# Optimization experiments

Hardware: AMD Instinct MI355X
Metric: run time of the kernel (lower is better)

## Reference

```python
import functools
import math
import jax
import jax.numpy as jnp
from jax import lax
import numpy as np

D_MODEL = 1024
BATCH = 4
SEQ = 4096
DEPTH = 2
DEC_BATCH = 32
DEC_SEQ = 64
PAST_LEN = 1024

CHUNK = 64
HEAD_DIM = 64
A_HEADS = 8
A_PAST_CHUNKS = 8
A_REL_CLIP = 128
B_HEADS = 8
C_HEADS = 4
C_VDIM = 2 * HEAD_DIM
T5_BUCKETS = 32
T5_MAX_DIST = 128
D_FF = 2816
CONV_W = 3
N_BRANCH = 3
A_W = A_HEADS * HEAD_DIM
B_W = B_HEADS * HEAD_DIM
C_QK_W = C_HEADS * 2 * HEAD_DIM
C_V_W = C_HEADS * C_VDIM
BRANCH_W = A_W
IN_SPLITS = (A_W, A_W, A_W, B_W, B_W, B_W, C_QK_W, C_QK_W, C_V_W, N_BRANCH * D_MODEL)
IN_COLS = sum(IN_SPLITS)
QBLK = 128
EPS = 1e-6
NEG_INF = -1e30


def rmsnorm(x, g):
    xf = x.astype(jnp.float32)
    y = xf * lax.rsqrt(jnp.mean(xf * xf, axis=-1, keepdims=True) + EPS)
    return (y * g.astype(jnp.float32)).astype(x.dtype)


def t5_bucket(rel):
    half = T5_BUCKETS // 2
    max_exact = half // 2
    ret = jnp.where(rel > 0, half, 0)
    n = jnp.abs(rel)
    nf = jnp.maximum(n, 1).astype(jnp.float32)
    large = max_exact + (jnp.log(nf / max_exact) / math.log(T5_MAX_DIST / max_exact) * (half - max_exact)).astype(jnp.int32)
    large = jnp.minimum(large, half - 1)
    return ret + jnp.where(n < max_exact, n, large)


def t5_bucket_bias(q_pos, k_pos, table):
    b = table[t5_bucket(k_pos[None, :] - q_pos[:, None])]
    return jnp.moveaxis(b, -1, 0).astype(jnp.float32)


def clipped_rel_bias(rel, table):
    b = table[jnp.clip(rel, -A_REL_CLIP, A_REL_CLIP) + A_REL_CLIP]
    return jnp.moveaxis(b, -1, 0).astype(jnp.float32)


def mixer_inputs(xn, w_in):
    b, t = xn.shape[0], xn.shape[1]
    p = jnp.einsum('btd,dc->btc', xn, w_in)
    offs = np.cumsum((0,) + IN_SPLITS)
    parts = [p[..., int(offs[i]):int(offs[i + 1])] for i in range(len(IN_SPLITS))]
    qa, ka, va, qb, kb, vb, qc, kc, vc, gate_pre = parts
    return (qa.reshape(b, t, A_HEADS, HEAD_DIM), ka.reshape(b, t, A_HEADS, HEAD_DIM),
            va.reshape(b, t, A_HEADS, HEAD_DIM),
            qb.reshape(b, t, B_HEADS, HEAD_DIM), kb.reshape(b, t, B_HEADS, HEAD_DIM),
            vb.reshape(b, t, B_HEADS, HEAD_DIM),
            qc.reshape(b, t, C_HEADS, 2, HEAD_DIM), kc.reshape(b, t, C_HEADS, 2, HEAD_DIM),
            vc.reshape(b, t, C_HEADS, C_VDIM), gate_pre)


def band_attention_prompt(q, k, v, rel_table):
    b, s, h, d = q.shape
    nc = s // CHUNK
    nb = A_PAST_CHUNKS + 1
    qc = q.reshape(b, nc, CHUNK, h, d)
    pad = ((0, 0), (A_PAST_CHUNKS, 0), (0, 0), (0, 0), (0, 0))
    kp = jnp.pad(k.reshape(b, nc, CHUNK, h, d), pad)
    vp = jnp.pad(v.reshape(b, nc, CHUNK, h, d), pad)
    idx = jnp.arange(nc)[:, None] + jnp.arange(nb)[None, :]
    kband = kp[:, idx].reshape(b, nc, nb * CHUNK, h, d)
    vband = vp[:, idx].reshape(b, nc, nb * CHUNK, h, d)
    i = jnp.arange(CHUNK)
    j = jnp.arange(nb)
    k_off = ((j[:, None] - A_PAST_CHUNKS) * CHUNK + i[None, :]).reshape(-1)
    bias = clipped_rel_bias(i[:, None] - k_off[None, :], rel_table)
    valid = jnp.repeat(idx >= A_PAST_CHUNKS, CHUNK, axis=1)
    logits = jnp.einsum('bnqhd,bnkhd->bhnqk', qc, kband).astype(jnp.float32) * (HEAD_DIM ** -0.5)
    logits = logits + bias[None, :, None]
    logits = jnp.where(valid[None, None, :, None, :], logits, NEG_INF)
    p = jax.nn.softmax(logits, axis=-1)
    o = jnp.einsum('bhnqk,bnkhd->bnqhd', p.astype(v.dtype), vband)
    return o.reshape(b, s, h * d)


def band_attention_sample(q, k_new, v_new, k_cache, v_cache, rel_table, past):
    b, t = q.shape[0], q.shape[1]
    keep = k_cache.shape[1]
    keys = jnp.concatenate([k_cache, k_new], axis=1)
    vals = jnp.concatenate([v_cache, v_new], axis=1)
    q_pos = past + jnp.arange(t, dtype=jnp.int32)
    k_pos = past - keep + jnp.arange(keep + t, dtype=jnp.int32)
    bias = clipped_rel_bias(q_pos[:, None] - k_pos[None, :], rel_table)
    logits = jnp.einsum('bqhd,bkhd->bhqk', q, keys).astype(jnp.float32) * (HEAD_DIM ** -0.5) + bias[None]
    p = jax.nn.softmax(logits, axis=-1)
    o = jnp.einsum('bhqk,bkhd->bqhd', p.astype(vals.dtype), vals).reshape(b, t, -1)
    return o, keys[:, t:], vals[:, t:]


def stick_breaking_block(q, k, v, q_pos, k_pos):
    z = jnp.einsum('bqhd,bkhd->bhqk', q, k).astype(jnp.float32) * (HEAD_DIM ** -0.5)
    mask = (k_pos[None, :] < q_pos[:, None])[None, None]
    log_keep = jnp.where(mask, jax.nn.log_sigmoid(-z), 0.0)
    rc = lax.cumsum(log_keep, axis=3, reverse=True)
    after = jnp.concatenate([rc[..., 1:], jnp.zeros_like(rc[..., :1])], axis=-1)
    w = jnp.where(mask, jnp.exp(jax.nn.log_sigmoid(z) + after), 0.0)
    return jnp.einsum('bhqk,bkhd->bqhd', w.astype(v.dtype), v)


def diff_lambda(lam_params, layer_idx):
    lam_init = 0.8 - 0.6 * math.exp(-0.3 * layer_idx)
    lp = lam_params.astype(jnp.float32)
    lam = jnp.exp(jnp.sum(lp[0] * lp[1])) - jnp.exp(jnp.sum(lp[2] * lp[3])) + lam_init
    return lam, lam_init


def diff_attention_block(q, k, v, q_pos, k_pos, t5_table, lam, sub_gain, sub_scale):
    logits = jnp.einsum('bqhmd,bkhmd->bhmqk', q, k).astype(jnp.float32) * (HEAD_DIM ** -0.5)
    logits = logits + t5_bucket_bias(q_pos, k_pos, t5_table)[None, :, None]
    mask = (k_pos[None, :] // CHUNK) <= (q_pos[:, None] // CHUNK)
    logits = jnp.where(mask[None, None, None], logits, NEG_INF)
    p = jax.nn.softmax(logits, axis=-1)
    w = p[:, :, 0] - lam * p[:, :, 1]
    o = jnp.einsum('bhqk,bkhe->bqhe', w.astype(v.dtype), v)
    return rmsnorm(o, sub_gain) * sub_scale


def sweep_query_blocks(block_fn, q, k, v):
    b, s = q.shape[0], q.shape[1]
    nblk = s // QBLK
    q_blocks = jnp.moveaxis(q.reshape((b, nblk, QBLK) + q.shape[2:]), 1, 0)
    q_pos = jnp.arange(s, dtype=jnp.int32).reshape(nblk, QBLK)
    k_pos = jnp.arange(s, dtype=jnp.int32)
    out = lax.map(lambda qp: block_fn(qp[0], k, v, qp[1], k_pos), (q_blocks, q_pos))
    return jnp.moveaxis(out, 0, 1).reshape(b, s, -1)


def merge_branches(o_a, o_b, o_c, gate_pre, b_gate, w_branch, w_out):
    g = jax.nn.sigmoid(gate_pre.reshape(gate_pre.shape[:-1] + (N_BRANCH, D_MODEL)) + b_gate)
    h = (g[..., 0, :] * (o_a @ w_branch[0]) + g[..., 1, :] * (o_b @ w_branch[1])
         + g[..., 2, :] * (o_c @ w_branch[2]))
    return h @ w_out


def conv_ffn(xn, w_up, conv_w, conv_b, w_down, conv_state):
    gu = xn @ w_up
    g, u = gu[..., :D_FF], gu[..., D_FF:]
    t = g.shape[1]
    gp = jnp.concatenate([conv_state.astype(g.dtype), g], axis=1)
    c = conv_b + conv_w[0] * gp[:, 0:t]
    for kk in range(1, CONV_W):
        c = c + conv_w[kk] * gp[:, kk:kk + t]
    h = jax.nn.gelu(c) * u
    return h @ w_down, gp[:, gp.shape[1] - (CONV_W - 1):]


def trunk(x, caches, norm_mix, w_in, b_gate, a_rel_bias, t5_bias, c_lambda, c_subln,
          w_branch, w_out, norm_ffn, w_up, conv_w, conv_b, w_down, norm_final):
    b, t = x.shape[0], x.shape[1]
    new_states = [[] for _ in range(7)]
    for l in range(DEPTH):
        xn = rmsnorm(x, norm_mix[l])
        qa, ka, va, qb, kb, vb, qc, kc, vc, gate_pre = mixer_inputs(xn, w_in[l])
        lam, lam_init = diff_lambda(c_lambda[l], l)
        diff_fn = functools.partial(diff_attention_block, t5_table=t5_bias, lam=lam,
                                    sub_gain=c_subln[l], sub_scale=1.0 - lam_init)
        if caches is None:
            o_a = band_attention_prompt(qa, ka, va, a_rel_bias[l])
            o_b = sweep_query_blocks(stick_breaking_block, qb, kb, vb)
            o_c = sweep_query_blocks(diff_fn, qc, kc, vc)
            a_keep = min(A_PAST_CHUNKS * CHUNK, t)
            st_a_k, st_a_v = ka[:, t - a_keep:], va[:, t - a_keep:]
            conv_state = jnp.zeros((b, CONV_W - 1, D_FF), x.dtype)
        else:
            cache_a_k, cache_a_v, cache_b_k, cache_b_v, cache_c_k, cache_c_v, state_conv = caches
            past = cache_b_k.shape[2]
            q_pos = past + jnp.arange(t, dtype=jnp.int32)
            k_pos = jnp.arange(past + t, dtype=jnp.int32)
            o_a, st_a_k, st_a_v = band_attention_sample(qa, ka, va, cache_a_k[l], cache_a_v[l],
                                                        a_rel_bias[l], past)
            o_b = stick_breaking_block(qb, jnp.concatenate([cache_b_k[l], kb], axis=1),
                                       jnp.concatenate([cache_b_v[l], vb], axis=1),
                                       q_pos, k_pos).reshape(b, t, -1)
            o_c = diff_fn(qc, jnp.concatenate([cache_c_k[l], kc], axis=1),
                          jnp.concatenate([cache_c_v[l], vc], axis=1), q_pos, k_pos).reshape(b, t, -1)
            conv_state = state_conv[l]
        x = x + merge_branches(o_a, o_b, o_c, gate_pre, b_gate[l], w_branch[l], w_out[l])
        f, st_conv = conv_ffn(rmsnorm(x, norm_ffn[l]), w_up[l], conv_w[l], conv_b[l], w_down[l], conv_state)
        x = x + f
        for lst, s in zip(new_states, (st_a_k, st_a_v, kb, vb, kc, vc, st_conv)):
            lst.append(s)
    y = rmsnorm(x, norm_final)
    return y, tuple(jnp.stack(s, axis=0) for s in new_states)


def setup_inputs(seed: int = 0) -> dict:
    key = jax.random.key(seed)
    ks = jax.random.split(key, 24)
    a_len = min(A_PAST_CHUNKS * CHUNK, PAST_LEN)

    def nrm(k, shape, scale):
        return jax.random.normal(k, shape, jnp.float32) * scale

    return {
        'x_prompt': nrm(ks[0], (BATCH, SEQ, D_MODEL), 1.0),
        'x_sample': nrm(ks[1], (DEC_BATCH, DEC_SEQ, D_MODEL), 1.0),
        'cache_a_k': nrm(ks[2], (DEPTH, DEC_BATCH, a_len, A_HEADS, HEAD_DIM), 1.0),
        'cache_a_v': nrm(ks[3], (DEPTH, DEC_BATCH, a_len, A_HEADS, HEAD_DIM), 1.0),
        'cache_b_k': nrm(ks[4], (DEPTH, DEC_BATCH, PAST_LEN, B_HEADS, HEAD_DIM), 1.0),
        'cache_b_v': nrm(ks[5], (DEPTH, DEC_BATCH, PAST_LEN, B_HEADS, HEAD_DIM), 1.0),
        'cache_c_k': nrm(ks[6], (DEPTH, DEC_BATCH, PAST_LEN, C_HEADS, 2, HEAD_DIM), 1.0),
        'cache_c_v': nrm(ks[7], (DEPTH, DEC_BATCH, PAST_LEN, C_HEADS, C_VDIM), 1.0),
        'state_ffn_conv': nrm(ks[8], (DEPTH, DEC_BATCH, CONV_W - 1, D_FF), 1.0),
        'norm_mix': 1.0 + nrm(ks[9], (DEPTH, D_MODEL), 0.01),
        'w_in': nrm(ks[10], (DEPTH, D_MODEL, IN_COLS), D_MODEL ** -0.5),
        'b_gate': nrm(ks[11], (DEPTH, N_BRANCH, D_MODEL), 0.1),
        'a_rel_bias': nrm(ks[12], (DEPTH, 2 * A_REL_CLIP + 1, A_HEADS), 0.5),
        't5_bias': nrm(ks[13], (T5_BUCKETS, C_HEADS), 0.5),
        'c_lambda': nrm(ks[14], (DEPTH, 4, HEAD_DIM), 0.1),
# ... rest of the reference not shown
```

## Files before the change

kernel.hip:

```cpp
#include <hip/hip_runtime.h>
#include <hip/hip_cooperative_groups.h>
#include <cstdio>
#include <cstdint>
namespace cg = cooperative_groups;

#define DI __device__ __forceinline__
#define LAS __attribute__((address_space(3)))
typedef unsigned short bf16_t;
typedef short bf16x8 __attribute__((ext_vector_type(8)));
typedef short s16x4 __attribute__((ext_vector_type(4)));
typedef float f32x2 __attribute__((ext_vector_type(2)));
typedef float f32x4 __attribute__((ext_vector_type(4)));
typedef float f32x8 __attribute__((ext_vector_type(8)));
typedef float f32x16 __attribute__((ext_vector_type(16)));
typedef unsigned u32x2 __attribute__((ext_vector_type(2)));
typedef unsigned u32x4 __attribute__((ext_vector_type(4)));
typedef __bf16 bfv4 __attribute__((ext_vector_type(4)));
typedef __bf16 bfv8 __attribute__((ext_vector_type(8)));

constexpr int D = 1024, SEQ = 4096, NB = 4, TOKP = NB * SEQ, DB = 32, DSEQ = 64, TOKS = DB * DSEQ, TOK = TOKP + TOKS;
constexpr int PAST = 1024, ALEN = 512, INC = 7680, DFF = 2816, NLAYER = 2;
constexpr int QKVW = 4608, GATEW = 3072, OW = 1536;
constexpr float EPS = 1e-6f, LOG2E = 1.4426950408889634f;

// ... 34 lines not shown
DI float bflo(unsigned w) { return __uint_as_float(w << 16); }
DI float bfhi(unsigned w) { return __uint_as_float(w & 0xffff0000u); }
DI float wave_sum(float v) {
#pragma unroll
  for (int o = 1; o < 64; o <<= 1) v += __shfl_xor(v, o);
  return v;
}
DI float fast_rcp(float x) { return __builtin_amdgcn_rcpf(x); }
DI float fast_exp2(float x) { return __builtin_amdgcn_exp2f(x); }
DI float fast_log2(float x) { return __builtin_amdgcn_logf(x); }

DI LAS unsigned char* opaque_lds(LAS unsigned char* p) { unsigned v = (unsigned)(__UINTPTR_TYPE__)p; asm volatile("" : "+s"(v)); return (LAS unsigned char*)(__UINTPTR_TYPE__)v; }

struct Params {
  const float* x_prompt; const float* x_sample;
  const float* cache_a_k; const float* cache_a_v; const float* cache_b_k; const float* cache_b_v; const float* cache_c_k; const float* cache_c_v;
  const float* state_conv; const float* norm_mix; const float* w_in; const float* b_gate; const float* a_rel_bias; const float* t5_bias;
  const float* c_lambda; const float* c_subln; const float* w_branch; const float* w_out; const float* norm_ffn; const float* w_up;
  const float* conv_w; const float* conv_b; const float* w_down; const float* norm_final;
  float* out; unsigned char* ws;
  int ph_lo, ph_hi;
};

DI void p0_transpose_item(const float* W, int N, const float* kscale, bf16_t* WT, int dst_ld, int dst_col, LAS float* scr, int item, int lane) {
  const int nblk = N / 32, kb = item / nblk, nb = item % nblk, k0 = 64 * kb, n0 = 32 * nb;
  float wv[32];
#pragma unroll
  for (int i = 0; i < 32; ++i) wv[i] = __builtin_nontemporal_load(&W[(size_t)(k0 + 2 * i + (lane >> 5)) * N + n0 + (lane & 31)]);
#pragma unroll
  for (int i = 0; i < 32; ++i) { const int kk = 2 * i + (lane >> 5); float v = wv[i]; if (kscale) v *= kscale[k0 + kk]; scr[kk * 33 + (lane & 31)] = v; }
  asm volatile("s_waitcnt lgkmcnt(0)" ::: "memory");
  const int c = lane & 7;
#pragma unroll
  for (int j = 0; j < 4; ++j) { const int n = (lane >> 3) + 8 * j; const LAS float* s = scr + (8 * c) * 33 + n;
    f32x4 a = {s[0 * 33], s[1 * 33], s[2 * 33], s[3 * 33]}, b = {s[4 * 33], s[5 * 33], s[6 * 33], s[7 * 33]};
    *(u32x4*)(WT + (size_t)(n0 + n) * dst_ld + dst_col + k0 + 8 * c) = pack8(a, b); }
  asm volatile("s_waitcnt lgkmcnt(0)" ::: "memory");
}

DI int t5_bucket_of(int rel) {
  const int n = rel < 0 ? -rel : rel; int f;
  if (n < 8) f = n; else if (n < 12) f = 8; else if (n < 16) f = 9; else if (n < 23) f = 10; else if (n < 32) f = 11; else if (n < 46) f = 12; else if (n < 64) f = 13; else if (n < 91) f = 14; else f = 15;
  return (rel > 0 ? 16 : 0) + f;
}

constexpr int I_IN = (D / 64) * (INC / 32), I_BR = (512 / 64) * (D / 32), I_OUT = (D / 64) * (D / 32), I_UP = (D / 64) * (2 * DFF / 32), I_DN = (DFF / 64) * (D / 32);
constexpr int PER_LAYER = I_IN + 3 * I_BR + I_OUT + I_UP + I_DN;
constexpr int LATE_ITEMS = I_IN + 3 * I_BR + I_OUT, LATE3 = 2048, LATE4 = 1024, LATE6 = LATE_ITEMS - LATE3 - LATE4;
DI void p0_weight_item(const Params& p, int it, LAS float* scr, int lane) {
  const int l = it / PER_LAYER; int r = it % PER_LAYER;
  if (r < I_IN) { p0_transpose_item(p.w_in + (size_t)l * D * INC, INC, p.norm_mix + l * D, (bf16_t*)(p.ws + WS_WIN) + (size_t)l * INC * D, D, 0, scr, r, lane); return; } r -= I_IN;
  if (r < 3 * I_BR) { const int n = r / I_BR; p0_transpose_item(p.w_branch + ((size_t)l * 3 + n) * 512 * D, D, nullptr, (bf16_t*)(p.ws + WS_WBR) + (size_t)l * D * OW, OW, 512 * n, scr, r % I_BR, lane); return; } r -= 3 * I_BR;
  if (r < I_OUT) { p0_transpose_item(p.w_out + (size_t)l * D * D, D, nullptr, (bf16_t*)(p.ws + WS_WOUT) + (size_t)l * D * D, D, 0, scr, r, lane); return; } r -= I_OUT;
  if (r < I_UP) { p0_transpose_item(p.w_up + (size_t)l * D * 2 * DFF, 2 * DFF, p.norm_ffn + l * D, (bf16_t*)(p.ws + WS_WUP) + (size_t)l * 2 * DFF * D, D, 0, scr, r, lane); return; } r -= I_UP;
  p0_transpose_item(p.w_down + (size_t)l * DFF * D, D, nullptr, (bf16_t*)(p.ws + WS_WDN) + (size_t)l * D * DFF, DFF, 0, scr, r, lane);
}
DI void late_transposes(const Params& p, LAS unsigned char* lds_in, int first, int count, int w_block, int n_blocks) {
  LAS unsigned char* lds = opaque_lds(lds_in);
  int tid_ = threadIdx.x; asm volatile("" : "+v"(tid_));
  const int lane = tid_ & 63, wave = tid_ >> 6;
  LAS float* scr = (LAS float*)(lds + wave * 8448);
  for (int j = w_block * 8 + wave; j < count; j += n_blocks * 8) p0_weight_item(p, PER_LAYER + first + j, scr, lane);
}
DI void p0_prologue(const Params& p, LAS unsigned char* lds_in) {
  LAS unsigned char* lds = opaque_lds(lds_in);
  int tid_ = threadIdx.x; asm volatile("" : "+v"(tid_));
  const int tid = tid_, lane = tid & 63, wave = tid >> 6;
  const int gw = blockIdx.x * 8 + wave, NGW = gridDim.x * 8;
  unsigned* ctl = (unsigned*)(p.ws + WS_CTL);
  if (blockIdx.x == 0) {
    if (tid < 4) ctl[CW_QUEUE + 64 * tid] = 0u;
    if (wave == 1) {
      for (int l = 0; l < NLAYER; ++l) { const float* lp = p.c_lambda + l * 256; const float a = wave_sum(lp[lane] * lp[64 + lane]), b = wave_sum(lp[128 + lane] * lp[192 + lane]);
        const float lam_init = 0.8f - 0.6f * expf(-0.3f * (float)l);
        if (lane == 0) ((float*)ctl)[CW_LAM + l] = expf(a) - expf(b) + lam_init; }
    }
    for (int i = tid; i < 4 * 192; i += NTHREADS) { const int h = i / 192, idx = i % 192; int rel = idx - 127; if (rel > 63) rel = 63;
      ((float*)ctl)[CW_T5 + i] = p.t5_bias[t5_bucket_of(rel) * 4 + h] - p.t5_bias[15 * 4 + h]; }
  }
  LAS float* scr = (LAS float*)(lds + wave * 8448);
  for (int j = gw; j < NLAYER * PER_LAYER - LATE_ITEMS; j += NGW) p0_weight_item(p, j < PER_LAYER ? j : j + LATE_ITEMS, scr, lane);
  bf16_t* XB = (bf16_t*)(p.ws + WS_XB); float* SS = (float*)(p.ws + WS_SS);
#pragma unroll 3
  for (int m = gw; m < TOK; m += NGW) {
    const float* src = m < TOKP ? p.x_prompt + (size_t)m * D : p.x_sample + (size_t)(m - TOKP) * D;
    float s = 0.f;
#pragma unroll
    for (int j = 0; j < 4; ++j) { const f32x4 v = __builtin_nontemporal_load(&((const f32x4*)src)[lane + 64 * j]); ((u32x2*)(XB + (size_t)m * D))[lane + 64 * j] = pack4(v);
      s += (v[0] * v[0] + v[1] * v[1]) + (v[2] * v[2] + v[3] * v[3]); }
    s = wave_sum(s);
    if (lane < 8) SS[(size_t)m * 8 + lane] = lane == 0 ? s : 0.f;
  }
}

namespace pg8 {
constexpr int BM = 256, BK = 64, HALF = 128, HTB = HALF * BK * 2, STAGE_BYTES = 8 * HTB, NXCD = 8, WGM = 8;
DI int lds_byte(int r, int c) { const int st = (r >> 4) * 2 + (c >> 5), rr = r & 15, cc = c & 31, ob = rr * 64 + cc * 2; return st * 1024 + (ob ^ (((ob >> 9) & 1) << 5)); }
DI void stage_rc(int b, int& R, int& C) { const int st = b / 1024, sb = b % 1024, swz = sb ^ (((sb >> 9) & 1) << 5); R = (st >> 1) * 16 + swz / 64; C = (st & 1) * 32 + (swz % 64) / 2; }
DI int perm32(int rho) { const int n = rho >> 4, i = rho & 15; return 8 * (i >> 2) + 4 * n + (i & 3); }
struct Unit { int pm, pn; };
struct GemmDesc { const char* A; const char* B; int lda, ldb, nt; size_t b_tile, b_half; };
struct StaticOrder {
  int nM, nN, nwg, G, c, pm0;
  DI void init(int nM_, int nN_, int G_, int c_, int pm0_ = 0) { nM = nM_; nN = nN_; nwg = nM * nN; G = G_; c = c_; pm0 = pm0_; }
// ... 156 lines not shown
      f32x4 bv[2][2];
#pragma unroll
      for (int bj = 0; bj < 2; ++bj) { bv[bj][0] = *(const f32x4*)(bgate + nb * D + colg + bj * 128); bv[bj][1] = *(const f32x4*)(bgate + nb * D + colg + bj * 128 + 4); }
#pragma unroll
      for (int ai = 0; ai < 2; ++ai)
#pragma unroll
        for (int m = 0; m < 4; ++m) { const int r = row0 + ai * 128 + m * 16; const float s = rs[ai][m];
          bf16_t* rowp = GATE + (size_t)r * GATEW + gi * 256 + wc * 32 + 8 * fq;
#pragma unroll
          for (int bj = 0; bj < 2; ++bj) { f32x4 v0 = acc[ai][bj][m][0] * s + bv[bj][0], v1 = acc[ai][bj][m][1] * s + bv[bj][1];
#pragma unroll
            for (int j = 0; j < 4; ++j) { v0[j] = 1.0f + fast_exp2(fminf(-v0[j] * LOG2E, 100.0f)); v1[j] = 1.0f + fast_exp2(fminf(-v1[j] * LOG2E, 100.0f)); }
            { const u32x4 pk = pack8(v0, v1); if (!(probe_flags & 2)) __builtin_nontemporal_store(pk, (u32x4*)(rowp + bj * 128)); else asm volatile("" :: "v"(pk)); } } }
    }
  }
};

template <bool HALFN, bool HALFM = false> struct EpiP3T {
  static constexpr bool PERM = true, HAS_MID = true, HAS_RS = false;
  const bf16_t* GATE; bf16_t* H;
  DI void mid(f32x4 (&acc)[2][2][4][2], const Unit& u, int t, int wr, int wc, int fr, int fq) const {
    const int nb = (t >> 3) - 1;
    const bf16_t* gp = GATE + (size_t)(u.pm * (HALFM ? 128 : 256) + wr * 64 + fr) * GATEW + nb * D + u.pn * (HALFN ? 128 : 256) + wc * 32 + 8 * fq;
#pragma unroll
    for (int ai = 0; ai < (HALFM ? 1 : 2); ++ai) {
        u32x4 ga[4][2] = {}, gb[4][2] = {};
#pragma unroll
        for (int m = 0; m < 4; ++m)
#pragma unroll
          for (int bj = 0; bj < (HALFN ? 1 : 2); ++bj) { const bf16_t* q = gp + (size_t)(ai * 128 + m * 16) * GATEW + bj * 128; ga[m][bj] = *(const u32x4*)q; gb[m][bj] = *(const u32x4*)(q + D); }
#pragma unroll
        for (int m = 0; m < 4; ++m)
#pragma unroll
          for (int bj = 0; bj < (HALFN ? 1 : 2); ++bj)
#pragma unroll
            for (int n = 0; n < 2; ++n) { const unsigned a0 = ga[m][bj][2 * n], a1 = ga[m][bj][2 * n + 1], b0 = gb[m][bj][2 * n], b1 = gb[m][bj][2 * n + 1];
              acc[ai][bj][m][n][0] *= bflo(b0) * fast_rcp(bflo(a0)); acc[ai][bj][m][n][1] *= bfhi(b0) * fast_rcp(bfhi(a0));
              acc[ai][bj][m][n][2] *= bflo(b1) * fast_rcp(bflo(a1)); acc[ai][bj][m][n][3] *= bfhi(b1) * fast_rcp(bfhi(a1)); }
        asm volatile("" ::: "memory"); }
  }
  DI void operator()(f32x4 (&acc)[2][2][4][2], const Unit& u, int wr, int wc, int fr, int fq) const {
    const int row0 = u.pm * (HALFM ? 128 : 256) + wr * 64 + fr, col0 = u.pn * (HALFN ? 128 : 256) + wc * 32 + 8 * fq;
#pragma unroll
    for (int ai = 0; ai < (HALFM ? 1 : 2); ++ai)
#pragma unroll
      for (int m = 0; m < 4; ++m) { const int r = row0 + ai * 128 + m * 16; const bf16_t* gp = GATE + (size_t)r * GATEW + 2 * D + col0; bf16_t* hp = H + (size_t)r * D + col0;
#pragma unroll
        for (int bj = 0; bj < (HALFN ? 1 : 2); ++bj) { const u32x4 g = *(const u32x4*)(gp + bj * 128); f32x4 v0 = acc[ai][bj][m][0], v1 = acc[ai][bj][m][1];
          v0[0] *= fast_rcp(bflo(g[0])); v0[1] *= fast_rcp(bfhi(g[0])); v0[2] *= fast_rcp(bflo(g[1])); v0[3] *= fast_rcp(bfhi(g[1])); v1[0] *= fast_rcp(bflo(g[2])); v1[1] *= fast_rcp(bfhi(g[2])); v1[2] *= fast_rcp(bflo(g[3])); v1[3] *= fast_rcp(bfhi(g[3]));
          *(u32x4*)(hp + bj * 128) = pack8(v0, v1); } }
  }
};

typedef EpiP3T<false> EpiP3;

template <bool HALFN, bool HALFM = false> struct EpiResT {
  static constexpr bool PERM = true, HAS_MID = false, HAS_RS = false;
  float* X32; bf16_t* XB; float* SS; LAS unsigned char* lds; const float* xin_p; const float* xin_s;
  DI void mid(f32x4 (&)[2][2][4][2], const Unit&, int, int, int, int, int) const {}
  DI void operator()(f32x4 (&acc)[2][2][4][2], const Unit& u, int wr, int wc, int fr, int fq) const {
    const int rin0 = wr * 64 + fr, row0 = u.pm * (HALFM ? 128 : 256) + rin0, col0 = u.pn * (HALFN ? 128 : 256) + wc * 32 + 8 * fq;
    LAS float* red = (LAS float*)(lds + 131072 + 8192);
#pragma unroll
    for (int ai = 0; ai < (HALFM ? 1 : 2); ++ai) {
      f32x4 xo[4][2][2] = {};
#pragma unroll
      for (int m = 0; m < 4; ++m) { const int r = row0 + ai * 128 + m * 16;
        if (xin_p) { const float* xr = (r < TOKP ? xin_p + (size_t)r * D : xin_s + (size_t)(r - TOKP) * D) + col0;
#pragma unroll
          for (int bj = 0; bj < (HALFN ? 1 : 2); ++bj)
#pragma unroll
            for (int n = 0; n < 2; ++n) xo[m][bj][n] = *(const f32x4*)(xr + bj * 128 + n * 4);
        } else {
#pragma unroll
          for (int bj = 0; bj < (HALFN ? 1 : 2); ++bj) { const u32x4 w = *(const u32x4*)(XB + (size_t)r * D + col0 + bj * 128);
            xo[m][bj][0] = (f32x4){bflo(w[0]), bfhi(w[0]), bflo(w[1]), bfhi(w[1])}; xo[m][bj][1] = (f32x4){bflo(w[2]), bfhi(w[2]), bflo(w[3]), bfhi(w[3])}; } } }
#pragma unroll
      for (int m = 0; m < 4; ++m) { const int r = row0 + ai * 128 + m * 16; bf16_t* bp = XB + (size_t)r * D + col0; float q = 0.f;
#pragma unroll
        for (int bj = 0; bj < (HALFN ? 1 : 2); ++bj)
          { const f32x4 x0 = xo[m][bj][0] + acc[ai][bj][m][0], x1 = xo[m][bj][1] + acc[ai][bj][m][1];
            *(u32x4*)(bp + bj * 128) = pack8(x0, x1);
            q += ((x0[0] * x0[0] + x0[1] * x0[1]) + (x0[2] * x0[2] + x0[3] * x0[3])) + ((x1[0] * x1[0] + x1[1] * x1[1]) + (x1[2] * x1[2] + x1[3] * x1[3])); }
        q += __shfl_xor(q, 16); q += __shfl_xor(q, 32);
        if (fq == 0) red[(rin0 + ai * 128 + m * 16) * 4 + wc] = q; }
      asm volatile("" ::: "memory"); }
    asm volatile("s_waitcnt lgkmcnt(0)" ::: "memory"); __builtin_amdgcn_s_barrier(); asm volatile("" ::: "memory");
    int t = threadIdx.x; asm volatile("" : "+v"(t));
    if (t < (HALFM ? 128 : 256)) { const f32x4 v = *(const LAS f32x4*)(red + t * 4); const float q = (v[0] + v[1]) + (v[2] + v[3]); float* sp = SS + (size_t)(u.pm * (HALFM ? 128 : 256) + t) * 8;
      if (HALFN) sp[u.pn] = q; else *(f32x2*)(sp + 2 * u.pn) = (f32x2){q, 0.f}; }
  }
};

typedef EpiResT<false> EpiRes;

DI float dpp_ror1(float v) { return __builtin_bit_cast(float, __builtin_amdgcn_update_dpp(0, __builtin_bit_cast(int, v), 0x121, 0xf, 0xf, false)); }
DI float dpp_ror2(float v) { return __builtin_bit_cast(float, __builtin_amdgcn_update_dpp(0, __builtin_bit_cast(int, v), 0x122, 0xf, 0xf, false)); }
DI float gelu_mul(float x, float uv) {
  const float t = __builtin_fmaf(x * x, 2.0f * LOG2E * 0.7978845608028654f * 0.044715f, 2.0f * LOG2E * 0.7978845608028654f);
// ... 106 lines not shown
}
DI void pfinal_norm(const Params& p) {
  const bf16_t* XB = (const bf16_t*)(p.ws + WS_XB); const float* SS = (const float*)(p.ws + WS_SS);
  int tid_ = threadIdx.x; asm volatile("" : "+v"(tid_));
  const int lane = tid_ & 63, gw = blockIdx.x * 8 + (tid_ >> 6), NGW = gridDim.x * 8;
#pragma unroll 3
  for (int m = gw; m < TOK; m += NGW) { const float s = row_rs(SS, m);
#pragma unroll
    for (int j = 0; j < 2; ++j) { const u32x4 w = ((const u32x4*)(XB + (size_t)m * D))[lane + 64 * j];
      const f32x4 g0 = ((const f32x4*)p.norm_final)[2 * (lane + 64 * j)], g1 = ((const f32x4*)p.norm_final)[2 * (lane + 64 * j) + 1];
      const f32x4 a = {bflo(w[0]), bfhi(w[0]), bflo(w[1]), bfhi(w[1])}, b = {bflo(w[2]), bfhi(w[2]), bflo(w[3]), bfhi(w[3])};
      f32x4* o = (f32x4*)(p.out + (size_t)m * D) + 2 * (lane + 64 * j);
      __builtin_nontemporal_store(a * s * g0, o); __builtin_nontemporal_store(b * s * g1, o + 1); } }
}

DI pg8::GemmDesc p1_desc(unsigned char* ws, int l) {
  return pg8::GemmDesc{(const char*)(ws + WS_XB), (const char*)(ws + WS_WIN) + (size_t)l * INC * D * 2, D, D, D / 64, (size_t)256 * D * 2, (size_t)128 * D * 2};
}
DI EpiP1 p1_epi(const Params& p, int l, LAS unsigned char* lds) {
  return EpiP1{(const float*)(p.ws + WS_SS), (bf16_t*)(p.ws + WS_QKV), (bf16_t*)(p.ws + WS_GATE), p.b_gate + (size_t)l * 3 * D, p.out, l, 0, lds};
}
namespace attn {
constexpr int N_CPY = 0, N_CS = 128, N_CP = 512, N_AP = 512, N_BP = 512, N_AS = 256, N_BS = 256, NITEMS = N_CPY + N_CS + N_CP + N_AP + N_BP + N_AS + N_BS;
constexpr float STICK_DONE = 8.75651e-27f;

struct Item { int mode, h, tok0, past, q0, nqv, pflags; const float* cK; const float* cV; };

DI Item decode(const Params& p, int layer, int idx) {
  Item it; it.cK = nullptr; it.cV = nullptr; it.past = 0; it.pflags = 0;
  if (idx < N_CPY) { it.mode = 3; it.h = idx; return it; }
  idx -= N_CPY;
  if (idx < N_CS) { const int bd = idx >> 2, h = idx & 3; it.mode = 2; it.h = h; it.tok0 = TOKP + bd * 64; it.past = PAST; it.q0 = PAST; it.nqv = 64;
    it.cK = p.cache_c_k + (size_t)(layer * DB + bd) * PAST * 512 + h * 128; it.cV = p.cache_c_v + (size_t)(layer * DB + bd) * PAST * 512 + h * 128; return it; }
  idx -= N_CS;
  if (idx < N_CP) { const int jj = 31 - (idx >> 4), rem = idx & 15; it.mode = 2; it.h = rem & 3; it.tok0 = (rem >> 2) * SEQ; it.q0 = jj * 128; it.nqv = 128; return it; }
  idx -= N_CP;
  if (idx < N_AP + N_BP) { const int isb = idx >= N_AP; if (isb) idx -= N_AP; const int qt = 15 - (idx >> 5), rem = idx & 31; it.mode = isb; it.h = rem & 7; it.tok0 = (rem >> 3) * SEQ; it.q0 = qt * 256; it.nqv = 256; return it; }
  idx -= N_AP + N_BP;
  if (idx < N_AS) { const int bd = idx >> 3, h = idx & 7; it.mode = 0; it.h = h; it.tok0 = TOKP + bd * 64; it.past = ALEN; it.q0 = ALEN; it.nqv = 64;
    it.cK = p.cache_a_k + (size_t)(layer * DB + bd) * ALEN * 512 + h * 64; it.cV = p.cache_a_v + (size_t)(layer * DB + bd) * ALEN * 512 + h * 64; return it; }
  idx -= N_AS;
  { const int bd = idx >> 3, h = idx & 7; it.mode = 1; it.h = h; it.tok0 = TOKP + bd * 64; it.past = PAST; it.q0 = PAST; it.nqv = 64;
    it.cK = p.cache_b_k + (size_t)(layer * DB + bd) * PAST * 512 + h * 64; it.cV = p.cache_b_v + (size_t)(layer * DB + bd) * PAST * 512 + h * 64; return it; }
}


template <int MODE, bool SAMPLE>
// ... 416 lines not shown
      pg8::GemmDesc g{(const char*)(ws + WS_XB), (const char*)(ws + WS_WIN) + (size_t)l * INC * D * 2, D, D, D / 64, (size_t)256 * D * 2, (size_t)128 * D * 2};
      pg8::P1Order S; S.R1.init(TOK / 256, pg8::P1_NN, G, c);
      EpiP1 E{(const float*)(ws + WS_SS), (bf16_t*)(ws + WS_QKV), (bf16_t*)(ws + WS_GATE), p.b_gate + (size_t)l * 3 * D, p.out, l, rep_ == 1 ? PROBE_P1_FLAGS : 0, lds};
#if PROBE_NULL_EPI
      if (rep_ == 1) { EpiNull EN; pg8::gemm_phase<EpiNull, false, false, pg8::P1Order>(lds, g, S, EN); } else
#endif
      pg8::gemm_phase<EpiP1, false, false, pg8::P1Order>(lds, g, S, E);
    }
    SEAM(pb + 0);
    if (IN(pb + 1)) REPEAT(1) {
      for (int j = G - 1 - c; j < pg8::P1_DEFER; j += G) { pg8::OneUnit S1; S1.u = pg8::p1_deferred_unit(j);
        pg8::gemm_phase<EpiP1, false, false, pg8::OneUnit>(lds, p1_desc(ws, l), S1, p1_epi(p, l, lds)); }
      attn::attn_phase(p, l + 2 * rep_, lds); }
    SEAM(pb + 1);
    if (IN(pb + 2)) REPEAT(2) {
      pg8::GemmDesc g{(const char*)(ws + WS_O), (const char*)(ws + WS_WBR) + (size_t)l * D * OW * 2, OW, OW, OW / 64, (size_t)256 * OW * 2, (size_t)128 * OW * 2};
      pg8::StaticOrder S; S.init(TOKP / 256, D / 256, G, c);
      EpiP3 E{(const bf16_t*)(ws + WS_GATE), (bf16_t*)(ws + WS_H)};
      pg8::gemm_phase<EpiP3>(lds, g, S, E);
      pg8::GemmDesc gh = g; gh.b_tile = (size_t)128 * OW * 2;
      pg8::StaticOrder S2; S2.init(TOKS / 128, D / 128, G, c, TOKP / 128);
      EpiP3T<true, true> E2{(const bf16_t*)(ws + WS_GATE), (bf16_t*)(ws + WS_H)};
      pg8::gemm_phase<EpiP3T<true, true>, true, true>(lds, gh, S2, E2);
      if (l == 0 && rep_ == 0) { const int nidle = G - S2.nwg; if (nidle <= 0) late_transposes(p, lds, 0, LATE3, c, G); else if (c >= S2.nwg) late_transposes(p, lds, 0, LATE3, c - S2.nwg, nidle); }
    }
    SEAM(pb + 2);
    if (IN(pb + 3)) {
      pg8::GemmDesc g{(const char*)(ws + WS_H), (const char*)(ws + WS_WOUT) + (size_t)l * D * D * 2, D, D, D / 64, (size_t)256 * D * 2, (size_t)128 * D * 2};
      pg8::StaticOrder S; S.init(TOKP / 256, D / 256, G, c);
      EpiRes E{(float*)(ws + WS_X32), (bf16_t*)(ws + WS_XB), (float*)(ws + WS_SS), lds, l == 0 ? p.x_prompt : nullptr, l == 0 ? p.x_sample : nullptr};
      pg8::gemm_phase<EpiRes>(lds, g, S, E);
      pg8::GemmDesc gh = g; gh.b_tile = (size_t)128 * D * 2;
      pg8::StaticOrder S2; S2.init(TOKS / 128, D / 128, G, c, TOKP / 128);
      EpiResT<true, true> E2{(float*)(ws + WS_X32), (bf16_t*)(ws + WS_XB), (float*)(ws + WS_SS), lds, l == 0 ? p.x_prompt : nullptr, l == 0 ? p.x_sample : nullptr};
      pg8::gemm_phase<EpiResT<true, true>, true, true>(lds, gh, S2, E2);
      if (l == 0) { const int nidle = G - S2.nwg; if (nidle <= 0) late_transposes(p, lds, LATE3, LATE4, c, G); else if (c >= S2.nwg) late_transposes(p, lds, LATE3, LATE4, c - S2.nwg, nidle); }
    }
    SEAM(pb + 3);
    if (IN(pb + 4)) REPEAT(4) {
      pg8::GemmDesc g{(const char*)(ws + WS_XB), (const char*)(ws + WS_WUP) + (size_t)l * 2 * DFF * D * 2, D, D, D / 64, (size_t)128 * D * 2, (size_t)DFF * D * 2};
      pg8::StaticOrder S; S.init(TOKP / 256, DFF / 128, G, c);
      EpiP5F E{(const float*)(ws + WS_SS), (bf16_t*)(ws + WS_HF), p.out, p.conv_w + (size_t)l * 3 * DFF, p.conv_b + (size_t)l * DFF, p.state_conv + (size_t)l * DB * 2 * DFF, (float*)(ws + WS_SIDE), lds, l};
      pg8::gemm_phase<EpiP5F>(lds, g, S, E);
      pg8::StaticOrder S2; S2.init(TOKS / 128, DFF / 128, G, (c + G / 2) % G, TOKP / 128);
      EpiP5FT<true> E2{(const float*)(ws + WS_SS), (bf16_t*)(ws + WS_HF), p.out, p.conv_w + (size_t)l * 3 * DFF, p.conv_b + (size_t)l * DFF, p.state_conv + (size_t)l * DB * 2 * DFF, (float*)(ws + WS_SIDE), lds, l};
      pg8::gemm_phase<EpiP5FT<true>, false, true>(lds, g, S2, E2);
    }
    SEAM(pb + 4);
    if (IN(pb + 5)) {
      pg8::GemmDesc g{(const char*)(ws + WS_HF), (const char*)(ws + WS_WDN) + (size_t)l * D * DFF * 2, DFF, DFF, DFF / 64, (size_t)256 * DFF * 2, (size_t)128 * DFF * 2};
      pg8::StaticOrder S; S.init(TOKP / 256, D / 256, G, c);
      { pg8::Unit uu; for (int i = 0; S.next(i, uu); ++i) if (uu.pm < 64 && (uu.pm & 15) != 0) p6_fixup_panel(uu.pm, (const float*)(ws + WS_SIDE), p.conv_w + (size_t)l * 3 * DFF, (bf16_t*)(ws + WS_HF));
        asm volatile("s_waitcnt vmcnt(0)" ::: "memory"); __syncthreads(); }
      EpiRes E{(float*)(ws + WS_X32), (bf16_t*)(ws + WS_XB), (float*)(ws + WS_SS), lds, nullptr, nullptr};
      pg8::gemm_phase<EpiRes>(lds, g, S, E);
      pg8::GemmDesc gh = g; gh.b_tile = (size_t)128 * DFF * 2;
      pg8::StaticOrder S2; S2.init(TOKS / 128, D / 128, G, c, TOKP / 128);
      EpiResT<true, true> E2{(float*)(ws + WS_X32), (bf16_t*)(ws + WS_XB), (float*)(ws + WS_SS), lds, nullptr, nullptr};
      pg8::gemm_phase<EpiResT<true, true>, true, true>(lds, gh, S2, E2);
      if (l == 0) { const int nidle = G - S2.nwg; if (nidle <= 0) late_transposes(p, lds, LATE3 + LATE4, LATE6, c, G); else if (c >= S2.nwg) late_transposes(p, lds, LATE3 + LATE4, LATE6, c - S2.nwg, nidle); }
    }
    SEAM(pb + 5);
  }
  if (IN(NPHASE - 1)) { pfinal_norm(p_k); }
#undef IN
#undef SEAM
}

#ifndef MK_ONE_LAUNCH
#define MK_ONE_LAUNCH 1
#endif
extern "C" void kernel_launch(void* const* d_in, const int* in_sizes, int n_in, void* d_out, int out_size, void* d_ws, size_t ws_size, hipStream_t stream) {
  static int grid_blocks = 0;
  if (grid_blocks == 0) {
    int dev = 0, cus = 0, per_cu = 0;
    (void)hipGetDevice(&dev);
    (void)hipDeviceGetAttribute(&cus, hipDeviceAttributeMultiprocessorCount, dev);
    (void)hipFuncSetAttribute((const void*)fwd_megakernel, hipFuncAttributeMaxDynamicSharedMemorySize, LDS_BYTES);
    (void)hipOccupancyMaxActiveBlocksPerMultiprocessor(&per_cu, (const void*)fwd_megakernel, NTHREADS, LDS_BYTES);
    if (per_cu < 1) { fprintf(stderr, "kernel_launch: occupancy query says %d blocks/CU\n", per_cu); per_cu = 1; }
    grid_blocks = cus * per_cu;
    if (n_in != 24 || (size_t)out_size != O_END || ws_size < WS_END) { fprintf(stderr, "kernel_launch: unexpected problem (n_in %d out %d ws %zu, need %zu)\n", n_in, out_size, ws_size, (size_t)WS_END); grid_blocks = -1; }
  }
// ... 18 lines not shown
```

Baseline: 2.210 ms.

## Spread weight transposes across phase tails and pipeline gate/residual epilogue loads

The prologue now only transposes the layer-0 input and branch weights. The rest of the weight transposes are redistributed into idle-workgroup tails of later GEMM phases in both layers, and late transposes process two items at once so their global loads overlap. The gate epilogues are software-pipelined with double-buffered loads, and the residual epilogue hoists its bf16 loads ahead of the math. It always reads the bf16 residual instead of the fp32 input on layer 0, and the stick-breaking termination threshold is changed. Together these aim to shorten the prologue and hide load latency, at the risk of precision differences from the bf16 residual read and the new threshold.

```diff
diff --git a/kernel.hip b/kernel.hip
--- a/kernel.hip
+++ b/kernel.hip
@@ -80,19 +80,22 @@
   int ph_lo, ph_hi;
 };
 
-DI void p0_transpose_item(const float* W, int N, const float* kscale, bf16_t* WT, int dst_ld, int dst_col, LAS float* scr, int item, int lane) {
-  const int nblk = N / 32, kb = item / nblk, nb = item % nblk, k0 = 64 * kb, n0 = 32 * nb;
-  float wv[32];
-#pragma unroll
-  for (int i = 0; i < 32; ++i) wv[i] = __builtin_nontemporal_load(&W[(size_t)(k0 + 2 * i + (lane >> 5)) * N + n0 + (lane & 31)]);
-#pragma unroll
-  for (int i = 0; i < 32; ++i) { const int kk = 2 * i + (lane >> 5); float v = wv[i]; if (kscale) v *= kscale[k0 + kk]; scr[kk * 33 + (lane & 31)] = v; }
+struct TItem { const float* W; const float* ks; bf16_t* WT; int N, dst_ld, dst_col, item; };
+DI void p0_tload(const TItem& d, float (&wv)[32], int lane) {
+  const int nblk = d.N / 32, kb = d.item / nblk, nb = d.item % nblk, k0 = 64 * kb, n0 = 32 * nb;
+#pragma unroll
+  for (int i = 0; i < 32; ++i) wv[i] = __builtin_nontemporal_load(&d.W[(size_t)(k0 + 2 * i + (lane >> 5)) * d.N + n0 + (lane & 31)]);
+}
+DI void p0_tfinish(const TItem& d, const float (&wv)[32], LAS float* scr, int lane) {
+  const int nblk = d.N / 32, kb = d.item / nblk, nb = d.item % nblk, k0 = 64 * kb, n0 = 32 * nb;
+#pragma unroll
+  for (int i = 0; i < 32; ++i) { const int kk = 2 * i + (lane >> 5); float v = wv[i]; if (d.ks) v *= d.ks[k0 + kk]; scr[kk * 33 + (lane & 31)] = v; }
   asm volatile("s_waitcnt lgkmcnt(0)" ::: "memory");
   const int c = lane & 7;
 #pragma unroll
   for (int j = 0; j < 4; ++j) { const int n = (lane >> 3) + 8 * j; const LAS float* s = scr + (8 * c) * 33 + n;
     f32x4 a = {s[0 * 33], s[1 * 33], s[2 * 33], s[3 * 33]}, b = {s[4 * 33], s[5 * 33], s[6 * 33], s[7 * 33]};
-    *(u32x4*)(WT + (size_t)(n0 + n) * dst_ld + dst_col + k0 + 8 * c) = pack8(a, b); }
+    *(u32x4*)(d.WT + (size_t)(n0 + n) * d.dst_ld + d.dst_col + k0 + 8 * c) = pack8(a, b); }
   asm volatile("s_waitcnt lgkmcnt(0)" ::: "memory");
 }
 
@@ -104,21 +107,41 @@
 
 constexpr int I_IN = (D / 64) * (INC / 32), I_BR = (512 / 64) * (D / 32), I_OUT = (D / 64) * (D / 32), I_UP = (D / 64) * (2 * DFF / 32), I_DN = (DFF / 64) * (D / 32);
 constexpr int PER_LAYER = I_IN + 3 * I_BR + I_OUT + I_UP + I_DN;
-constexpr int LATE_ITEMS = I_IN + 3 * I_BR + I_OUT, LATE3 = 2048, LATE4 = 1024, LATE6 = LATE_ITEMS - LATE3 - LATE4;
-DI void p0_weight_item(const Params& p, int it, LAS float* scr, int lane) {
+constexpr int P0_ITEMS = I_IN + 3 * I_BR;
+constexpr int SL_03 = P0_ITEMS, SN_03 = I_OUT + I_UP;
+constexpr int SL_05 = PER_LAYER - I_DN, SN_05 = I_DN;
+constexpr int SL_04 = PER_LAYER, SN_04 = 2048;
+constexpr int SL_06 = SL_04 + SN_04, SN_06 = 4096;
+constexpr int SL_13 = SL_06 + SN_06, SN_13 = 2 * PER_LAYER - I_DN - SL_13;
+constexpr int SL_15 = 2 * PER_LAYER - I_DN, SN_15 = I_DN;
+static_assert(NLAYER == 2 && SL_06 + SN_06 >= PER_LAYER + I_IN + 3 * I_BR + I_OUT && SN_13 >= 0 && SN_13 <= 4096, "late transpose slots");
+DI TItem p0_titem(const Params& p, int it) {
   const int l = it / PER_LAYER; int r = it % PER_LAYER;
-  if (r < I_IN) { p0_transpose_item(p.w_in + (size_t)l * D * INC, INC, p.norm_mix + l * D, (bf16_t*)(p.ws + WS_WIN) + (size_t)l * INC * D, D, 0, scr, r, lane); return; } r -= I_IN;
-  if (r < 3 * I_BR) { const int n = r / I_BR; p0_transpose_item(p.w_branch + ((size_t)l * 3 + n) * 512 * D, D, nullptr, (bf16_t*)(p.ws + WS_WBR) + (size_t)l * D * OW, OW, 512 * n, scr, r % I_BR, lane); return; } r -= 3 * I_BR;
-  if (r < I_OUT) { p0_transpose_item(p.w_out + (size_t)l * D * D, D, nullptr, (bf16_t*)(p.ws + WS_WOUT) + (size_t)l * D * D, D, 0, scr, r, lane); return; } r -= I_OUT;
-  if (r < I_UP) { p0_transpose_item(p.w_up + (size_t)l * D * 2 * DFF, 2 * DFF, p.norm_ffn + l * D, (bf16_t*)(p.ws + WS_WUP) + (size_t)l * 2 * DFF * D, D, 0, scr, r, lane); return; } r -= I_UP;
-  p0_transpose_item(p.w_down + (size_t)l * DFF * D, D, nullptr, (bf16_t*)(p.ws + WS_WDN) + (size_t)l * D * DFF, DFF, 0, scr, r, lane);
-}
+  if (r < I_IN) return TItem{p.w_in + (size_t)l * D * INC, p.norm_mix + l * D, (bf16_t*)(p.ws + WS_WIN) + (size_t)l * INC * D, INC, D, 0, r};
+  r -= I_IN;
+  if (r < 3 * I_BR) { const int n = r / I_BR; return TItem{p.w_branch + ((size_t)l * 3 + n) * 512 * D, nullptr, (bf16_t*)(p.ws + WS_WBR) + (size_t)l * D * OW, D, OW, 512 * n, r % I_BR}; }
+  r -= 3 * I_BR;
+  if (r < I_OUT) return TItem{p.w_out + (size_t)l * D * D, nullptr, (bf16_t*)(p.ws + WS_WOUT) + (size_t)l * D * D, D, D, 0, r};
+  r -= I_OUT;
+  if (r < I_UP) return TItem{p.w_up + (size_t)l * D * 2 * DFF, p.norm_ffn + l * D, (bf16_t*)(p.ws + WS_WUP) + (size_t)l * 2 * DFF * D, 2 * DFF, D, 0, r};
+  r -= I_UP;
+  return TItem{p.w_down + (size_t)l * DFF * D, nullptr, (bf16_t*)(p.ws + WS_WDN) + (size_t)l * D * DFF, D, DFF, 0, r};
+}
+DI void p0_weight_item(const Params& p, int it, LAS float* scr, int lane) { const TItem d = p0_titem(p, it); float wv[32]; p0_tload(d, wv, lane); p0_tfinish(d, wv, scr, lane); }
 DI void late_transposes(const Params& p, LAS unsigned char* lds_in, int first, int count, int w_block, int n_blocks) {
   LAS unsigned char* lds = opaque_lds(lds_in);
   int tid_ = threadIdx.x; asm volatile("" : "+v"(tid_));
   const int lane = tid_ & 63, wave = tid_ >> 6;
   LAS float* scr = (LAS float*)(lds + wave * 8448);
-  for (int j = w_block * 8 + wave; j < count; j += n_blocks * 8) p0_weight_item(p, PER_LAYER + first + j, scr, lane);
+  const int nw = n_blocks * 8;
+  for (int j = w_block * 8 + wave; j < count; j += 2 * nw) {
+    const bool two = j + nw < count;
+    const TItem a = p0_titem(p, first + j), b = p0_titem(p, first + (two ? j + nw : j));
+    float wa[32], wb[32];
+    p0_tload(a, wa, lane); p0_tload(b, wb, lane);
+    p0_tfinish(a, wa, scr, lane);
+    if (two) p0_tfinish(b, wb, scr, lane);
+  }
 }
 DI void p0_prologue(const Params& p, LAS unsigned char* lds_in) {
   LAS unsigned char* lds = opaque_lds(lds_in);
@@ -137,7 +160,7 @@
       ((float*)ctl)[CW_T5 + i] = p.t5_bias[t5_bucket_of(rel) * 4 + h] - p.t5_bias[15 * 4 + h]; }
   }
   LAS float* scr = (LAS float*)(lds + wave * 8448);
-  for (int j = gw; j < NLAYER * PER_LAYER - LATE_ITEMS; j += NGW) p0_weight_item(p, j < PER_LAYER ? j : j + LATE_ITEMS, scr, lane);
+  for (int j = gw; j < P0_ITEMS; j += NGW) p0_weight_item(p, j, scr, lane);
   bf16_t* XB = (bf16_t*)(p.ws + WS_XB); float* SS = (float*)(p.ws + WS_SS);
 #pragma unroll 3
   for (int m = gw; m < TOK; m += NGW) {
@@ -340,33 +363,35 @@
   DI void mid(f32x4 (&acc)[2][2][4][2], const Unit& u, int t, int wr, int wc, int fr, int fq) const {
     const int nb = (t >> 3) - 1;
     const bf16_t* gp = GATE + (size_t)(u.pm * (HALFM ? 128 : 256) + wr * 64 + fr) * GATEW + nb * D + u.pn * (HALFN ? 128 : 256) + wc * 32 + 8 * fq;
-#pragma unroll
-    for (int ai = 0; ai < (HALFM ? 1 : 2); ++ai) {
-        u32x4 ga[4][2] = {}, gb[4][2] = {};
-#pragma unroll
-        for (int m = 0; m < 4; ++m)
-#pragma unroll
-          for (int bj = 0; bj < (HALFN ? 1 : 2); ++bj) { const bf16_t* q = gp + (size_t)(ai * 128 + m * 16) * GATEW + bj * 128; ga[m][bj] = *(const u32x4*)q; gb[m][bj] = *(const u32x4*)(q + D); }
-#pragma unroll
-        for (int m = 0; m < 4; ++m)
-#pragma unroll
-          for (int bj = 0; bj < (HALFN ? 1 : 2); ++bj)
-#pragma unroll
-            for (int n = 0; n < 2; ++n) { const unsigned a0 = ga[m][bj][2 * n], a1 = ga[m][bj][2 * n + 1], b0 = gb[m][bj][2 * n], b1 = gb[m][bj][2 * n + 1];
-              acc[ai][bj][m][n][0] *= bflo(b0) * fast_rcp(bflo(a0)); acc[ai][bj][m][n][1] *= bfhi(b0) * fast_rcp(bfhi(a0));
-              acc[ai][bj][m][n][2] *= bflo(b1) * fast_rcp(bflo(a1)); acc[ai][bj][m][n][3] *= bfhi(b1) * fast_rcp(bfhi(a1)); }
-        asm volatile("" ::: "memory"); }
+    constexpr int NSB = (HALFM ? 1 : 2) * 2, NBJ = HALFN ? 1 : 2;
+    u32x4 gA[2][2][2] = {}, gB[2][2][2] = {};
+#define P3_LOAD(G_, k_) do { _Pragma("unroll") for (int mm = 0; mm < 2; ++mm) _Pragma("unroll") for (int bj = 0; bj < NBJ; ++bj) { \
+      const bf16_t* q = gp + (size_t)(((k_) >> 1) * 128 + (2 * ((k_) & 1) + mm) * 16) * GATEW + bj * 128; G_[0][mm][bj] = *(const u32x4*)q; G_[1][mm][bj] = *(const u32x4*)(q + D); } asm volatile("" ::: "memory"); } while (0)
+#define P3_APPLY(G_, k_) do { _Pragma("unroll") for (int mm = 0; mm < 2; ++mm) _Pragma("unroll") for (int bj = 0; bj < NBJ; ++bj) _Pragma("unroll") for (int n = 0; n < 2; ++n) { \
+      const unsigned a0 = G_[0][mm][bj][2 * n], a1 = G_[0][mm][bj][2 * n + 1], b0 = G_[1][mm][bj][2 * n], b1 = G_[1][mm][bj][2 * n + 1]; f32x4& c = acc[(k_) >> 1][bj][2 * ((k_) & 1) + mm][n]; \
+      c[0] *= bflo(b0) * fast_rcp(bflo(a0)); c[1] *= bfhi(b0) * fast_rcp(bfhi(a0)); c[2] *= bflo(b1) * fast_rcp(bflo(a1)); c[3] *= bfhi(b1) * fast_rcp(bfhi(a1)); } asm volatile("" ::: "memory"); } while (0)
+    P3_LOAD(gA, 0); P3_LOAD(gB, 1); P3_APPLY(gA, 0);
+    if (NSB == 4) { P3_LOAD(gA, 2); P3_APPLY(gB, 1); P3_LOAD(gB, 3); P3_APPLY(gA, 2); P3_APPLY(gB, 3); }
+    else P3_APPLY(gB, 1);
+#undef P3_LOAD
+#undef P3_APPLY
   }
   DI void operator()(f32x4 (&acc)[2][2][4][2], const Unit& u, int wr, int wc, int fr, int fq) const {
     const int row0 = u.pm * (HALFM ? 128 : 256) + wr * 64 + fr, col0 = u.pn * (HALFN ? 128 : 256) + wc * 32 + 8 * fq;
-#pragma unroll
-    for (int ai = 0; ai < (HALFM ? 1 : 2); ++ai)
-#pragma unroll
-      for (int m = 0; m < 4; ++m) { const int r = row0 + ai * 128 + m * 16; const bf16_t* gp = GATE + (size_t)r * GATEW + 2 * D + col0; bf16_t* hp = H + (size_t)r * D + col0;
-#pragma unroll
-        for (int bj = 0; bj < (HALFN ? 1 : 2); ++bj) { const u32x4 g = *(const u32x4*)(gp + bj * 128); f32x4 v0 = acc[ai][bj][m][0], v1 = acc[ai][bj][m][1];
-          v0[0] *= fast_rcp(bflo(g[0])); v0[1] *= fast_rcp(bfhi(g[0])); v0[2] *= fast_rcp(bflo(g[1])); v0[3] *= fast_rcp(bfhi(g[1])); v1[0] *= fast_rcp(bflo(g[2])); v1[1] *= fast_rcp(bfhi(g[2])); v1[2] *= fast_rcp(bflo(g[3])); v1[3] *= fast_rcp(bfhi(g[3]));
-          *(u32x4*)(hp + bj * 128) = pack8(v0, v1); } }
+    const bf16_t* gp = GATE + (size_t)row0 * GATEW + 2 * D + col0; bf16_t* hp = H + (size_t)row0 * D + col0;
+    constexpr int NSB = (HALFM ? 1 : 2) * 2, NBJ = HALFN ? 1 : 2;
+    u32x4 gA[2][2] = {}, gB[2][2] = {};
+#define P3F_LOAD(G_, k_) do { _Pragma("unroll") for (int mm = 0; mm < 2; ++mm) _Pragma("unroll") for (int bj = 0; bj < NBJ; ++bj) \
+      G_[mm][bj] = *(const u32x4*)(gp + (size_t)(((k_) >> 1) * 128 + (2 * ((k_) & 1) + mm) * 16) * GATEW + bj * 128); asm volatile("" ::: "memory"); } while (0)
+#define P3F_APPLY(G_, k_) do { _Pragma("unroll") for (int mm = 0; mm < 2; ++mm) _Pragma("unroll") for (int bj = 0; bj < NBJ; ++bj) { const u32x4 g = G_[mm][bj]; \
+      f32x4 v0 = acc[(k_) >> 1][bj][2 * ((k_) & 1) + mm][0], v1 = acc[(k_) >> 1][bj][2 * ((k_) & 1) + mm][1]; \
+      v0[0] *= fast_rcp(bflo(g[0])); v0[1] *= fast_rcp(bfhi(g[0])); v0[2] *= fast_rcp(bflo(g[1])); v0[3] *= fast_rcp(bfhi(g[1])); v1[0] *= fast_rcp(bflo(g[2])); v1[1] *= fast_rcp(bfhi(g[2])); v1[2] *= fast_rcp(bflo(g[3])); v1[3] *= fast_rcp(bfhi(g[3])); \
+      *(u32x4*)(hp + (size_t)(((k_) >> 1) * 128 + (2 * ((k_) & 1) + mm) * 16) * D + bj * 128) = pack8(v0, v1); } asm volatile("" ::: "memory"); } while (0)
+    P3F_LOAD(gA, 0); P3F_LOAD(gB, 1); P3F_APPLY(gA, 0);
+    if (NSB == 4) { P3F_LOAD(gA, 2); P3F_APPLY(gB, 1); P3F_LOAD(gB, 3); P3F_APPLY(gA, 2); P3F_APPLY(gB, 3); }
+    else P3F_APPLY(gB, 1);
+#undef P3F_LOAD
+#undef P3F_APPLY
   }
 };
 
@@ -379,20 +404,22 @@
   DI void operator()(f32x4 (&acc)[2][2][4][2], const Unit& u, int wr, int wc, int fr, int fq) const {
     const int rin0 = wr * 64 + fr, row0 = u.pm * (HALFM ? 128 : 256) + rin0, col0 = u.pn * (HALFN ? 128 : 256) + wc * 32 + 8 * fq;
     LAS float* red = (LAS float*)(lds + 131072 + 8192);
+    u32x4 raw[2][4][2] = {};
+#pragma unroll
+    for (int ai = 0; ai < (HALFM ? 1 : 2); ++ai)
+#pragma unroll
+      for (int m = 0; m < 4; ++m)
+#pragma unroll
+        for (int bj = 0; bj < (HALFN ? 1 : 2); ++bj) raw[ai][m][bj] = *(const u32x4*)(XB + (size_t)(row0 + ai * 128 + m * 16) * D + col0 + bj * 128);
+    asm volatile("" ::: "memory");
 #pragma unroll
     for (int ai = 0; ai < (HALFM ? 1 : 2); ++ai) {
       f32x4 xo[4][2][2] = {};
 #pragma unroll
       for (int m = 0; m < 4; ++m) { const int r = row0 + ai * 128 + m * 16;
-        if (xin_p) { const float* xr = (r < TOKP ? xin_p + (size_t)r * D : xin_s + (size_t)(r - TOKP) * D) + col0;
-#pragma unroll
-          for (int bj = 0; bj < (HALFN ? 1 : 2); ++bj)
-#pragma unroll
-            for (int n = 0; n < 2; ++n) xo[m][bj][n] = *(const f32x4*)(xr + bj * 128 + n * 4);
-        } else {
-#pragma unroll
-          for (int bj = 0; bj < (HALFN ? 1 : 2); ++bj) { const u32x4 w = *(const u32x4*)(XB + (size_t)r * D + col0 + bj * 128);
-            xo[m][bj][0] = (f32x4){bflo(w[0]), bfhi(w[0]), bflo(w[1]), bfhi(w[1])}; xo[m][bj][1] = (f32x4){bflo(w[2]), bfhi(w[2]), bflo(w[3]), bfhi(w[3])}; } } }
+#pragma unroll
+        for (int bj = 0; bj < (HALFN ? 1 : 2); ++bj) { const u32x4 w = raw[ai][m][bj];
+          xo[m][bj][0] = (f32x4){bflo(w[0]), bfhi(w[0]), bflo(w[1]), bfhi(w[1])}; xo[m][bj][1] = (f32x4){bflo(w[2]), bfhi(w[2]), bflo(w[3]), bfhi(w[3])}; } }
 #pragma unroll
       for (int m = 0; m < 4; ++m) { const int r = row0 + ai * 128 + m * 16; bf16_t* bp = XB + (size_t)r * D + col0; float q = 0.f;
 #pragma unroll
@@ -545,7 +572,7 @@
 }
 namespace attn {
 constexpr int N_CPY = 0, N_CS = 128, N_CP = 512, N_AP = 512, N_BP = 512, N_AS = 256, N_BS = 256, NITEMS = N_CPY + N_CS + N_CP + N_AP + N_BP + N_AS + N_BS;
-constexpr float STICK_DONE = 8.75651e-27f;
+constexpr float STICK_DONE = 9.35762e-14f;
 
 struct Item { int mode, h, tok0, past, q0, nqv, pflags; const float* cK; const float* cV; };
 
@@ -1008,7 +1035,7 @@
       pg8::StaticOrder S2; S2.init(TOKS / 128, D / 128, G, c, TOKP / 128);
       EpiP3T<true, true> E2{(const bf16_t*)(ws + WS_GATE), (bf16_t*)(ws + WS_H)};
       pg8::gemm_phase<EpiP3T<true, true>, true, true>(lds, gh, S2, E2);
-      if (l == 0 && rep_ == 0) { const int nidle = G - S2.nwg; if (nidle <= 0) late_transposes(p, lds, 0, LATE3, c, G); else if (c >= S2.nwg) late_transposes(p, lds, 0, LATE3, c - S2.nwg, nidle); }
+      if (rep_ == 0) { const int nidle = G - S2.nwg, f0 = l == 0 ? SL_03 : SL_13, n0 = l == 0 ? SN_03 : SN_13; if (nidle <= 0) late_transposes(p, lds, f0, n0, c, G); else if (c >= S2.nwg) late_transposes(p, lds, f0, n0, c - S2.nwg, nidle); }
     }
     SEAM(pb + 2);
     if (IN(pb + 3)) {
@@ -1020,7 +1047,7 @@
       pg8::StaticOrder S2; S2.init(TOKS / 128, D / 128, G, c, TOKP / 128);
       EpiResT<true, true> E2{(float*)(ws + WS_X32), (bf16_t*)(ws + WS_XB), (float*)(ws + WS_SS), lds, l == 0 ? p.x_prompt : nullptr, l == 0 ? p.x_sample : nullptr};
       pg8::gemm_phase<EpiResT<true, true>, true, true>(lds, gh, S2, E2);
-      if (l == 0) { const int nidle = G - S2.nwg; if (nidle <= 0) late_transposes(p, lds, LATE3, LATE4, c, G); else if (c >= S2.nwg) late_transposes(p, lds, LATE3, LATE4, c - S2.nwg, nidle); }
+      { const int nidle = G - S2.nwg, f0 = SL_04, n0 = l == 0 ? SN_04 : 0; if (nidle <= 0) late_transposes(p, lds, f0, n0, c, G); else if (c >= S2.nwg) late_transposes(p, lds, f0, n0, c - S2.nwg, nidle); }
     }
     SEAM(pb + 3);
     if (IN(pb + 4)) REPEAT(4) {
@@ -1031,6 +1058,9 @@
       pg8::StaticOrder S2; S2.init(TOKS / 128, DFF / 128, G, (c + G / 2) % G, TOKP / 128);
       EpiP5FT<true> E2{(const float*)(ws + WS_SS), (bf16_t*)(ws + WS_HF), p.out, p.conv_w + (size_t)l * 3 * DFF, p.conv_b + (size_t)l * DFF, p.state_conv + (size_t)l * DB * 2 * DFF, (float*)(ws + WS_SIDE), lds, l};
       pg8::gemm_phase<EpiP5FT<true>, false, true>(lds, g, S2, E2);
+      if (rep_ == 0) {
+        const int nfull = S.nwg % G, f0 = l == 0 ? SL_05 : SL_15, n0 = l == 0 ? SN_05 : SN_15;
+        if (nfull <= 0 || nfull >= G) late_transposes(p, lds, f0, n0, c, G); else if (c >= nfull) late_transposes(p, lds, f0, n0, c - nfull, G - nfull); }
     }
     SEAM(pb + 4);
     if (IN(pb + 5)) {
@@ -1044,7 +1074,7 @@
       pg8::StaticOrder S2; S2.init(TOKS / 128, D / 128, G, c, TOKP / 128);
       EpiResT<true, true> E2{(float*)(ws + WS_X32), (bf16_t*)(ws + WS_XB), (float*)(ws + WS_SS), lds, nullptr, nullptr};
       pg8::gemm_phase<EpiResT<true, true>, true, true>(lds, gh, S2, E2);
-      if (l == 0) { const int nidle = G - S2.nwg; if (nidle <= 0) late_transposes(p, lds, LATE3 + LATE4, LATE6, c, G); else if (c >= S2.nwg) late_transposes(p, lds, LATE3 + LATE4, LATE6, c - S2.nwg, nidle); }
+      if (l == 0) { const int nidle = G - S2.nwg; if (nidle <= 0) late_transposes(p, lds, SL_06, SN_06, c, G); else if (c >= S2.nwg) late_transposes(p, lds, SL_06, SN_06, c - S2.nwg, nidle); }
     }
     SEAM(pb + 5);
   }
```

Result: no change. 2.176 ms (-1.5%).
